# Kernel optimization log

Hardware: AMD Instinct MI355X
Metric: run time of the kernel (lower is better)

Reference implementation:

```python
import jax, jax.numpy as jnp
from jax import lax
import numpy as np

D_MODEL = 1024
BATCH = 2
SEQ = 8192
DEPTH = 2

N_BRANCH = 4
BRANCH_WIDTH = D_MODEL // 4
EPS = 1e-6
CONV_CH = BRANCH_WIDTH
CONV_K = 31
GLA_HEADS = 4
GLA_DV = BRANCH_WIDTH // GLA_HEADS
GLA_DK = GLA_DV // 2
GLA_RANK = 16
GLA_TAU = 16.0
GLA_CHUNK = 64
ATT_HEADS = 4
ATT_KV_HEADS = 2
ATT_HD = BRANCH_WIDTH // ATT_HEADS
ATT_GROUP = ATT_HEADS // ATT_KV_HEADS
WINDOW = 128
ATT_BLOCK = 128
ROPE_THETA = 500000.0
ROPE_DIM = ATT_HD // 4
POOL_WIDTHS = (2, 4, 8, 16)
POOL_GROUP = BRANCH_WIDTH // len(POOL_WIDTHS)
D_FF = 4 * D_MODEL

IN_SPLITS = (
    2 * CONV_CH,
    GLA_HEADS * GLA_DK,
    GLA_HEADS * GLA_DK,
    GLA_HEADS * GLA_DV,
    GLA_HEADS * GLA_DV,
    2 * GLA_RANK,
    ATT_HEADS * ATT_HD,
    ATT_KV_HEADS * ATT_HD,
    ATT_KV_HEADS * ATT_HD,
    len(POOL_WIDTHS) * POOL_GROUP,
    N_BRANCH * D_MODEL,
)
D_IN = int(sum(IN_SPLITS))
IN_OFFSETS = [int(o) for o in np.cumsum(IN_SPLITS)[:-1]]


def rms_norm(x, g):
    xf = x.astype(jnp.float32)
    y = xf * lax.rsqrt(jnp.mean(xf * xf, axis=-1, keepdims=True) + EPS)
    return (y * g.astype(jnp.float32)).astype(x.dtype)


def conv_module(glu, conv_w, conv_b, ln_g, ln_b):
    a, gate = jnp.split(glu, 2, axis=-1)
    u = a * jax.nn.sigmoid(gate)
    y = lax.conv_general_dilated(
        u, conv_w[:, None, :], window_strides=(1,),
        padding=[(CONV_K // 2, CONV_K // 2)],
        dimension_numbers=("NWC", "WIO", "NWC"),
        feature_group_count=CONV_CH) + conv_b
    yf = y.astype(jnp.float32)
    mu = jnp.mean(yf, axis=-1, keepdims=True)
    var = jnp.mean(jnp.square(yf - mu), axis=-1, keepdims=True)
    yf = (yf - mu) * lax.rsqrt(var + EPS) * ln_g.astype(jnp.float32) + ln_b.astype(jnp.float32)
    return jax.nn.silu(yf).astype(glu.dtype)


def gla_one_direction(q, k, v, logg):
    b_, t, h, dk = q.shape
    dv = v.shape[-1]
    n = t // GLA_CHUNK

    def chunks(a):
        return jnp.swapaxes(a.reshape(b_, n, GLA_CHUNK, h, a.shape[-1]), 0, 1)

    bcum = jnp.cumsum(logg.reshape(b_, n, GLA_CHUNK, h, dk), axis=2)
    bcum = jnp.swapaxes(bcum, 0, 1)
    mask = jnp.tril(jnp.ones((GLA_CHUNK, GLA_CHUNK), dtype=bool))[None, :, :, None, None]

    def step(state, inp):
        qc, kc, vc, bc = inp
        decay = jnp.exp(jnp.where(mask, bc[:, :, None] - bc[:, None, :], -jnp.inf))
        scores = jnp.einsum('bihd,bjhd,bijhd->bhij', qc, kc, decay)
        o = (jnp.einsum('bhij,bjhe->bihe', scores, vc)
             + jnp.einsum('bihd,bhde->bihe', qc * jnp.exp(bc), state))
        blast = bc[:, -1]
        state = (jnp.exp(blast)[..., None] * state
                 + jnp.einsum('bjhd,bjhe->bhde', kc * jnp.exp(blast[:, None] - bc), vc))
        return state, o

    s0 = jnp.zeros((b_, h, dk, dv), jnp.float32)
    _, o = lax.scan(step, s0, (chunks(q), chunks(k), chunks(v), bcum))
    return jnp.swapaxes(o, 0, 1).reshape(b_, t, h, dv)


def gla_branch(gq, gk, gv, gr, glr, w_up, b_up, norm_g):
    b_, t, _ = gq.shape
    f32 = jnp.float32
    q = gq.astype(f32).reshape(b_, t, GLA_HEADS, GLA_DK) * (GLA_DK ** -0.5)
    k = gk.astype(f32).reshape(b_, t, GLA_HEADS, GLA_DK)
    v = gv.astype(f32).reshape(b_, t, GLA_HEADS, GLA_DV)
    z = jnp.einsum('btsr,srk->btsk', glr.reshape(b_, t, 2, GLA_RANK), w_up) + b_up
    logg = (jax.nn.log_sigmoid(z.astype(f32)) / GLA_TAU).reshape(b_, t, 2, GLA_HEADS, GLA_DK)
    o_f = gla_one_direction(q, k, v, logg[:, :, 0])
    o_b = jnp.flip(gla_one_direction(jnp.flip(q, 1), jnp.flip(k, 1), jnp.flip(v, 1),
                                     jnp.flip(logg[:, :, 1], 1)), 1)
    o = o_f + o_b
    o = o * lax.rsqrt(jnp.mean(o * o, axis=-1, keepdims=True) + EPS)
    o = o * norm_g.astype(f32).reshape(GLA_HEADS, GLA_DV)
    o = o * jax.nn.silu(gr.astype(f32).reshape(b_, t, GLA_HEADS, GLA_DV))
    return o.reshape(b_, t, GLA_HEADS * GLA_DV).astype(gq.dtype)


def partial_rope(x, pos):
    half = ROPE_DIM // 2
    inv = 1.0 / (ROPE_THETA ** (jnp.arange(0, ROPE_DIM, 2, dtype=jnp.float32) / ROPE_DIM))
    ang = pos.astype(jnp.float32)[:, None] * inv[None, :]
    cos = jnp.cos(ang)[None, :, None, :]
    sin = jnp.sin(ang)[None, :, None, :]
    xf = x.astype(jnp.float32)
    x1, x2, rest = xf[..., :half], xf[..., half:ROPE_DIM], xf[..., ROPE_DIM:]
    return jnp.concatenate([x1 * cos - x2 * sin, x2 * cos + x1 * sin, rest], axis=-1)


def window_attention(q, k, v, sink):
    b_, t = q.shape[0], q.shape[1]
    n = t // ATT_BLOCK
    qb = q.reshape(b_, n, ATT_BLOCK, ATT_KV_HEADS, ATT_GROUP, ATT_HD)

    def key_windows(a):
        ap = jnp.pad(a, ((0, 0), (ATT_BLOCK, ATT_BLOCK), (0, 0), (0, 0)))
        ap = ap.reshape(b_, n + 2, ATT_BLOCK, ATT_KV_HEADS, ATT_HD)
        return jnp.concatenate([ap[:, :-2], ap[:, 1:-1], ap[:, 2:]], axis=2)

    kw = key_windows(k)
    vw = key_windows(v)
    s = jnp.einsum('bnqkgd,bnskd->bnkgqs', qb, kw) * (ATT_HD ** -0.5)
    qpos = jnp.arange(n)[:, None] * ATT_BLOCK + jnp.arange(ATT_BLOCK)[None, :]
    kpos = jnp.arange(n)[:, None] * ATT_BLOCK - ATT_BLOCK + jnp.arange(3 * ATT_BLOCK)[None, :]
    valid = ((kpos[:, None, :] >= 0) & (kpos[:, None, :] < t)
             & (jnp.abs(qpos[:, :, None] - kpos[:, None, :]) <= WINDOW))
    s = jnp.where(valid[None, :, None, None], s, -jnp.inf)
    sk = sink.astype(jnp.float32).reshape(1, 1, ATT_KV_HEADS, ATT_GROUP, 1, 1)
    m = jnp.maximum(jnp.max(s, axis=-1, keepdims=True), sk)
    p = jnp.exp(s - m)
    denom = jnp.sum(p, axis=-1, keepdims=True) + jnp.exp(sk - m)
    o = jnp.einsum('bnkgqs,bnskd->bnqkgd', p / denom, vw)
    return o.reshape(b_, t, ATT_HEADS * ATT_HD)


def attention_branch(aq, ak, av, sink):
    b_, t, _ = aq.shape
    pos = jnp.arange(t)
    q = partial_rope(aq.reshape(b_, t, ATT_HEADS, ATT_HD), pos)
    k = partial_rope(ak.reshape(b_, t, ATT_KV_HEADS, ATT_HD), pos)
    v = av.astype(jnp.float32).reshape(b_, t, ATT_KV_HEADS, ATT_HD)
    return window_attention(q, k, v, sink).astype(aq.dtype)


def pool_branch(u, pool_w, pool_scale):
    b_, t, c = u.shape
    uf = u.astype(jnp.float32)
    cs = jnp.concatenate([jnp.zeros((b_, 1, c), jnp.float32), jnp.cumsum(uf, axis=1)], axis=1)
    pos = jnp.arange(t)
    outs = []
    for g, w in enumerate(POOL_WIDTHS):
        sl = slice(g * POOL_GROUP, (g + 1) * POOL_GROUP)
        lo = jnp.clip(pos - w // 2, 0, t)
        hi = jnp.clip(pos + w // 2, 0, t)
        csg = cs[:, :, sl]
        mean = (jnp.take(csg, hi, axis=1) - jnp.take(csg, lo, axis=1)) / (hi - lo).astype(jnp.float32)[None, :, None]
        outs.append(mean - uf[:, :, sl])
    d = jnp.stack(outs, axis=2)
    y = jnp.einsum('btgc,gcd->btgd', d, pool_w.astype(jnp.float32)).reshape(b_, t, c)
    return (y * pool_scale.astype(jnp.float32)).astype(u.dtype)


def mixer(xn, w_in, conv_w, conv_b, conv_ln_g, conv_ln_b, gla_w_up, gla_b_up, gla_norm_g,
          attn_sink, pool_w, pool_scale, w_branch, w_out):
    b_, t, _ = xn.shape
    h = xn @ w_in
    glu, gq, gk, gv, gr, glr, aq, ak, av, pin, gate = jnp.split(h, IN_OFFSETS, axis=-1)
    ya = conv_module(glu, conv_w, conv_b, conv_ln_g, conv_ln_b)
    yb = gla_branch(gq, gk, gv, gr, glr, gla_w_up, gla_b_up, gla_norm_g)
    yc = attention_branch(aq, ak, av, attn_sink)
    yd = pool_branch(pin, pool_w, pool_scale)
    ys = jnp.stack([ya, yb, yc, yd], axis=2)
    proj = jnp.einsum('btnc,ncd->btnd', ys, w_branch)
    g = jax.nn.sigmoid(gate.reshape(b_, t, N_BRANCH, D_MODEL))
    merged = jnp.sum(g * proj, axis=2)
    return merged @ w_out


def setup_inputs(seed: int = 0) -> dict:
    key = jax.random.key(seed)
    ks = jax.random.split(key, 19)
    nrm = jax.random.normal
    f32 = jnp.float32
    L = DEPTH
    return {
        "x": nrm(ks[0], (BATCH, SEQ, D_MODEL), f32),
        "norm_mix_g": 1.0 + 0.02 * nrm(ks[1], (L, D_MODEL), f32),
        "w_in": nrm(ks[2], (L, D_MODEL, D_IN), f32) * D_MODEL ** -0.5,
        "conv_w": nrm(ks[3], (L, CONV_K, CONV_CH), f32) * CONV_K ** -0.5,
        "conv_b": 0.02 * nrm(ks[4], (L, CONV_CH), f32),
        "conv_ln_g": 1.0 + 0.02 * nrm(ks[5], (L, CONV_CH), f32),
        "conv_ln_b": 0.02 * nrm(ks[6], (L, CONV_CH), f32),
        "gla_w_up": nrm(ks[7], (L, 2, GLA_RANK, GLA_HEADS * GLA_DK), f32) * GLA_RANK ** -0.5,
        "gla_b_up": 0.01 * nrm(ks[8], (L, 2, GLA_HEADS * GLA_DK), f32),
        "gla_norm_g": 1.0 + 0.02 * nrm(ks[9], (L, GLA_HEADS * GLA_DV), f32),
        "attn_sink": 0.5 * nrm(ks[10], (L, ATT_HEADS), f32),
        "pool_w": nrm(ks[11], (L, len(POOL_WIDTHS), POOL_GROUP, POOL_GROUP), f32) * POOL_GROUP ** -0.5,
        "pool_scale": 1.0 + 0.02 * nrm(ks[12], (L, BRANCH_WIDTH), f32),
        "w_branch": nrm(ks[13], (L, N_BRANCH, BRANCH_WIDTH, D_MODEL), f32) * BRANCH_WIDTH ** -0.5,
        "w_out": nrm(ks[14], (L, D_MODEL, D_MODEL), f32) * D_MODEL ** -0.5,
        "norm_ffn_g": 1.0 + 0.02 * nrm(ks[15], (L, D_MODEL), f32),
        "w_ffn_up": nrm(ks[16], (L, D_MODEL, D_FF), f32) * D_MODEL ** -0.5,
        "w_ffn_down": nrm(ks[17], (L, D_FF, D_MODEL), f32) * D_FF ** -0.5,
        "final_norm_g": 1.0 + 0.02 * nrm(ks[18], (D_MODEL,), f32),
    }


def reference(x, norm_mix_g, w_in, conv_w, conv_b, conv_ln_g, conv_ln_b, gla_w_up, gla_b_up,
              gla_norm_g, attn_sink, pool_w, pool_scale, w_branch, w_out, norm_ffn_g,
              w_ffn_up, w_ffn_down, final_norm_g):
    for l in range(DEPTH):
        xn = rms_norm(x, norm_mix_g[l])
        x = x + mixer(xn, w_in[l], conv_w[l], conv_b[l], conv_ln_g[l], conv_ln_b[l],
                      gla_w_up[l], gla_b_up[l], gla_norm_g[l], attn_sink[l],
                      pool_w[l], pool_scale[l], w_branch[l], w_out[l])
        hn = rms_norm(x, norm_ffn_g[l])
        x = x + jnp.square(jax.nn.relu(hn @ w_ffn_up[l])) @ w_ffn_down[l]
    return rms_norm(x, final_norm_g)
```

## Files before the change

kernel.hip:

```cpp
#ifndef CPU_EMU
#include <hip/hip_runtime.h>
#include <cstdio>
#include <cstdint>
#endif
#ifndef SEQ_T
#define SEQ_T 8192
#endif
#ifndef PH_MASK
#define PH_MASK 0xffff
#endif
#ifndef REP_KIND
#define REP_KIND -1
#endif
#ifndef N_LAUNCH_MODE
#define N_LAUNCH_MODE 1
#endif

typedef unsigned short bf16_t;
typedef short bf16x8 __attribute__((ext_vector_type(8)));
typedef short s16x4 __attribute__((ext_vector_type(4)));
typedef float f32x4 __attribute__((ext_vector_type(4)));
typedef float f32x16 __attribute__((ext_vector_type(16)));
typedef unsigned u32x4 __attribute__((ext_vector_type(4)));
typedef unsigned u32x2 __attribute__((ext_vector_type(2)));
#ifdef CPU_EMU
#define DEVI static inline
#define DEVM inline
DEVI float ex2(float x) { return exp2f(x); }
DEVI float lg2(float x) { return log2f(x); }
DEVI float rcpf_(float x) { return 1.0f / x; }
DEVI float rsqf_(float x) { return 1.0f / sqrtf(x); }
DEVI f32x16 mfma32(bf16x8 a, bf16x8 b, f32x16 c) { return emu_mfma32(a, b, c); }
DEVI void wave_sync() { emu_wave->bar.wait(); }
DEVI int rfl(int x) { return x; }
#else
#define DEVI __device__ __forceinline__
#define DEVM __device__ __forceinline__
DEVI float ex2(float x) { return __builtin_amdgcn_exp2f(x); }
DEVI float lg2(float x) { return __builtin_amdgcn_logf(x); }
DEVI float rcpf_(float x) { return __builtin_amdgcn_rcpf(x); }
DEVI float rsqf_(float x) { return __builtin_amdgcn_rsqf(x); }
DEVI f32x16 mfma32(bf16x8 a, bf16x8 b, f32x16 c) { return __builtin_amdgcn_mfma_f32_32x32x16_bf16(a, b, c, 0, 0, 0); }
DEVI void wave_sync() { asm volatile("s_waitcnt lgkmcnt(0)" ::: "memory"); }
DEVI int rfl(int x) { return __builtin_amdgcn_readfirstlane(x); }
#endif
#ifdef CPU_EMU
DEVI int launder_tid() { return (int)threadIdx.x; }
#else
DEVI int launder_tid() { int t = threadIdx.x; asm volatile("" : "+v"(t)); return t; }
#endif
DEVI unsigned f2bf(float f) { unsigned u = __builtin_bit_cast(unsigned, f); return (u + 0x7fffu + ((u >> 16) & 1u)) >> 16; }
DEVI unsigned pk2(float lo, float hi) { return f2bf(lo) | (f2bf(hi) << 16); }
DEVI float bf2f(unsigned h) { return __builtin_bit_cast(float, h << 16); }
DEVI float bflo(unsigned w) { return __builtin_bit_cast(float, w << 16); }
DEVI float bfhi(unsigned w) { return __builtin_bit_cast(float, w & 0xffff0000u); }
constexpr float LOG2E = 1.4426950408889634f, LN2 = 0.6931471805599453f;
DEVI float sigmoidf_(float x) { return rcpf_(1.0f + ex2(-x * LOG2E)); }
DEVI float siluf_(float x) { return x * sigmoidf_(x); }
DEVI float logsigf_(float z) { const float a = fabsf(z); return fminf(z, 0.f) - LN2 * lg2(1.0f + ex2(-a * LOG2E)); }
DEVI float wave_sum(float v) {
#pragma unroll
    for (int o = 1; o < 64; o <<= 1) v += __shfl_xor(v, o);
    return v;
}

constexpr int BATCH = 2, SEQ = SEQ_T, M = BATCH * SEQ, D = 1024, DFF = 4096, NLAYER = 2;
constexpr int DIN_SRC = 6176;
constexpr int NHB = 2304, NGATE = 4096, NIN = NHB + NGATE;
constexpr int C_GLUA = 0, C_GLUG = 256, C_GQ = 512, C_GK = 640, C_GV = 768, C_GR = 1024, C_Z = 1280, C_AQ = 1536, C_AK = 1792, C_AV = 1920, C_PIN = 2048;
constexpr int SRC_GLR = 1280;
constexpr int NCH = SEQ / 64;
constexpr int NAB = SEQ / 128;
constexpr float EPS = 1e-6f;
constexpr int NTHREADS = 512, NWAVES = 8;
enum { I_X = 0, I_NMG, I_WIN, I_CW, I_CB, I_CLG, I_CLB, I_WUP, I_BUP, I_GNG, I_SINK, I_PW, I_PS, I_WBR, I_WOUT, I_NFG, I_WFU, I_WFD, I_FNG, N_INPUTS };
constexpr size_t al256(size_t x) { return (x + 255) & ~(size_t)255; }
constexpr size_t OFF_CTL = 0, CTL_BYTES = 1u << 20;
constexpr size_t SZ_WIN = (size_t)NIN * D * 2, SZ_WBR = (size_t)4 * D * 256 * 2, SZ_WOUT = (size_t)D * D * 2, SZ_WUP = (size_t)DFF * D * 2, SZ_WDN = (size_t)D * DFF * 2;
constexpr size_t OFF_WIN = OFF_CTL + CTL_BYTES, OFF_WBR = OFF_WIN + SZ_WIN, OFF_WOUT = OFF_WBR + SZ_WBR, OFF_WUP = OFF_WOUT + SZ_WOUT, OFF_WDN = OFF_WUP + SZ_WUP;
constexpr size_t OFF_ROPE = OFF_WDN + SZ_WDN, SZ_ROPE = al256((size_t)SEQ * 8 * 8);
constexpr size_t OFF_XN = OFF_ROPE + SZ_ROPE, SZ_ACT = al256((size_t)M * D * 2);
constexpr size_t OFF_Y = OFF_XN + SZ_ACT;
constexpr size_t OFF_BIG = OFF_Y + SZ_ACT;
constexpr size_t OFF_HB = OFF_BIG, SZ_HB = al256((size_t)M * NHB * 2);
constexpr size_t OFF_GU = OFF_HB + SZ_HB, SZ_GU = al256((size_t)BATCH * 4 * 2 * NCH * 2048 * 4);
constexpr size_t OFF_GD = OFF_GU + SZ_GU, SZ_GD = al256((size_t)BATCH * 4 * 2 * NCH * 32 * 4);
constexpr size_t OFF_G = OFF_BIG, SZ_G = al256((size_t)M * NGATE * 2);
constexpr size_t OFF_UP = OFF_BIG;
constexpr size_t WS_END = OFF_BIG + (SZ_G > SZ_HB + SZ_GU + SZ_GD ? SZ_G : SZ_HB + SZ_GU + SZ_GD);
static_assert(WS_END <= 268435456, "workspace map exceeds 256 MiB");

struct Args { const float* in[N_INPUTS]; float* out; unsigned char* ws; int ph_lo, ph_hi; };

enum { PH_WCONV = 0, PH_NORM1, PH_GEMM_IN, PH_MIX1, PH_MIX2, PH_MIX3, PH_GEMM_G, PH_GEMM_M, PH_GEMM_O, PH_NORM2, PH_GEMM_U, PH_GEMM_D, PH_PER_LAYER };
constexpr int PH_FINAL = NLAYER * PH_PER_LAYER, N_PHASES = PH_FINAL + 1;

DEVI void transpose_item(const float* W, int ldw, int K, bf16_t* WT, int k0, int src_n0, int dst_n0, float* scr, int lane) {
#pragma unroll 8
    for (int i = 0; i < 32; ++i) { const int kk = 2 * i + (lane >> 5); scr[kk * 33 + (lane & 31)] = W[(size_t)(k0 + kk) * ldw + src_n0 + (lane & 31)]; }
    wave_sync();
    const int c = lane & 7;
#pragma unroll
    for (int j = 0; j < 4; ++j) { const int n = (lane >> 3) + 8 * j; const float* s = scr + (8 * c) * 33 + n;
        u32x4 o; o.x = pk2(s[0 * 33], s[1 * 33]); o.y = pk2(s[2 * 33], s[3 * 33]); o.z = pk2(s[4 * 33], s[5 * 33]); o.w = pk2(s[6 * 33], s[7 * 33]);
        *(u32x4*)(WT + (size_t)(dst_n0 + n) * K + k0 + 8 * c) = o; }
    wave_sync();
}
DEVI void zfold_item(const float* Win, const float* wup, bf16_t* WT, int k0, int zc0  , float* scr, int lane) {
    const int s = zc0 >> 7, kc = (zc0 & 127) + (lane & 31);
    float wu[16];
#pragma unroll
    for (int r = 0; r < 16; ++r) wu[r] = wup[(s * 16 + r) * 128 + kc];
    for (int i = 0; i < 32; ++i) { const int kk = 2 * i + (lane >> 5); const float* g = Win + (size_t)(k0 + kk) * DIN_SRC + SRC_GLR + s * 16; float a = 0.f;
#pragma unroll
        for (int r = 0; r < 16; ++r) a += g[r] * wu[r];
        scr[kk * 33 + (lane & 31)] = a; }
    wave_sync();
    const int c = lane & 7;
#pragma unroll
    for (int j = 0; j < 4; ++j) { const int n = (lane >> 3) + 8 * j; const float* sp = scr + (8 * c) * 33 + n;
        u32x4 o; o.x = pk2(sp[0 * 33], sp[1 * 33]); o.y = pk2(sp[2 * 33], sp[3 * 33]); o.z = pk2(sp[4 * 33], sp[5 * 33]); o.w = pk2(sp[6 * 33], sp[7 * 33]);
        *(u32x4*)(WT + (size_t)(C_Z + zc0 + n) * D + k0 + 8 * c) = o; }
    wave_sync();
}
DEVI void rope_entry(int pos, int i, float& c, float& s) {
    const double inv[8] = {1.0, 0.19392274474868576, 0.03760603093086393, 0.007292664737217109, 0.001414213562373095, 0.0002742481756762073, 5.318295896944988e-05, 1.031338537721246e-05};
    double iv = inv[0];
#pragma unroll
    for (int k = 1; k < 8; ++k) iv = (i == k) ? inv[k] : iv;
    double rev = (double)pos * iv * 0.15915494309189535; rev -= __builtin_rint(rev);
    double q4 = rev * 4.0; const double qn = __builtin_rint(q4); const double t = (q4 - qn) * 1.5707963267948966;
    const double t2 = t * t;
    double sp = t * (1.0 + t2 * (-1.0 / 6 + t2 * (1.0 / 120 + t2 * (-1.0 / 5040 + t2 * (1.0 / 362880 + t2 * (-1.0 / 39916800 + t2 * (1.0 / 6227020800.0)))))));
    double cp = 1.0 + t2 * (-0.5 + t2 * (1.0 / 24 + t2 * (-1.0 / 720 + t2 * (1.0 / 40320 + t2 * (-1.0 / 3628800 + t2 * (1.0 / 479001600.0))))));
    const int qi = ((int)qn) & 3;
    const double cs = (qi == 0) ? cp : (qi == 1) ? -sp : (qi == 2) ? -cp : sp;
    const double sn = (qi == 0) ? sp : (qi == 1) ? cp : (qi == 2) ? -sp : -cp;
    c = (float)cs; s = (float)sn;
}
DEVI void phase_wconv(const Args& a, unsigned char* lds, int layer) {
    const int tid = launder_tid(), lane = tid & 63, wave = rfl(tid >> 6);
    float* scr = (float*)(lds + wave * 8448);
    const int gw = blockIdx.x * NWAVES + wave, NGW = gridDim.x * NWAVES;
    const float* Win = a.in[I_WIN] + (size_t)layer * D * DIN_SRC; const float* wup = a.in[I_WUP] + (size_t)layer * 2 * 16 * 128;
    const float* Wbr = a.in[I_WBR] + (size_t)layer * 4 * 256 * D; const float* Wout = a.in[I_WOUT] + (size_t)layer * D * D;
    const float* Wfu = a.in[I_WFU] + (size_t)layer * D * DFF; const float* Wfd = a.in[I_WFD] + (size_t)layer * DFF * D;
    bf16_t* WIN_T = (bf16_t*)(a.ws + OFF_WIN); bf16_t* WBR_T = (bf16_t*)(a.ws + OFF_WBR); bf16_t* WOUT_T = (bf16_t*)(a.ws + OFF_WOUT);
    bf16_t* WUP_T = (bf16_t*)(a.ws + OFF_WUP); bf16_t* WDN_T = (bf16_t*)(a.ws + OFF_WDN);
    constexpr int I_IN = (D / 64) * (NIN / 32), I_BR = 4 * (256 / 64) * (D / 32), I_OUT = (D / 64) * (D / 32), I_UP = (D / 64) * (DFF / 32), I_DN = (DFF / 64) * (D / 32);
    constexpr int NITEMS = I_IN + I_BR + I_OUT + I_UP + I_DN;
    for (int it = gw; it < NITEMS; it += NGW) {
        int r = it;
        if (r < I_IN) { const int nblk = NIN / 32, kb = r / nblk, nb = r % nblk, n0 = nb * 32;
            if (n0 >= C_Z && n0 < C_AQ) zfold_item(Win, wup, WIN_T, kb * 64, n0 - C_Z, scr, lane);
            else transpose_item(Win, DIN_SRC, D, WIN_T, kb * 64, n0 < C_Z ? n0 : n0 - 224, n0, scr, lane);
            continue; } r -= I_IN;
        if (r < I_BR) { const int br = r / (I_BR / 4), q = r % (I_BR / 4), nblk = D / 32, kb = q / nblk, nb = q % nblk;
            transpose_item(Wbr + (size_t)br * 256 * D, D, 256, WBR_T + (size_t)br * D * 256, kb * 64, nb * 32, nb * 32, scr, lane); continue; } r -= I_BR;
        if (r < I_OUT) { const int nblk = D / 32, kb = r / nblk, nb = r % nblk; transpose_item(Wout, D, D, WOUT_T, kb * 64, nb * 32, nb * 32, scr, lane); continue; } r -= I_OUT;
        if (r < I_UP) { const int nblk = DFF / 32, kb = r / nblk, nb = r % nblk; transpose_item(Wfu, DFF, D, WUP_T, kb * 64, nb * 32, nb * 32, scr, lane); continue; } r -= I_UP;
        { const int nblk = D / 32, kb = r / nblk, nb = r % nblk; transpose_item(Wfd, D, DFF, WDN_T, kb * 64, nb * 32, nb * 32, scr, lane); }
    }
    if (layer == 0) { float* rope = (float*)(a.ws + OFF_ROPE);
        for (int e = blockIdx.x * NTHREADS + tid; e < SEQ * 8; e += gridDim.x * NTHREADS) { float c, s; rope_entry(e >> 3, e & 7, c, s); rope[2 * e] = c; rope[2 * e + 1] = s; } }
}

DEVI void phase_rmsnorm_bf16(const float* x, const float* g, bf16_t* out) {
    const int tid = launder_tid(), lane = tid & 63, wave = rfl(tid >> 6);
    const int gw = blockIdx.x * NWAVES + wave, NGW = gridDim.x * NWAVES;
    f32x4 gv[4];
#pragma unroll
    for (int j = 0; j < 4; ++j) gv[j] = *(const f32x4*)(g + 4 * lane + 256 * j);
    for (int m = gw; m < M; m += NGW) {
        const f32x4* xr = (const f32x4*)(x + (size_t)m * D) + lane; f32x4 v[4]; float s = 0.f;
#pragma unroll
        for (int j = 0; j < 4; ++j) { v[j] = xr[64 * j]; s += (v[j].x * v[j].x + v[j].y * v[j].y) + (v[j].z * v[j].z + v[j].w * v[j].w); }
        const float rstd = rsqf_(wave_sum(s) * (1.f / D) + EPS);
        u32x2* o8 = (u32x2*)(out + (size_t)m * D) + lane;
#pragma unroll
        for (int j = 0; j < 4; ++j) { u32x2 w; w.x = pk2(v[j].x * rstd * gv[j].x, v[j].y * rstd * gv[j].y); w.y = pk2(v[j].z * rstd * gv[j].z, v[j].w * rstd * gv[j].w); o8[64 * j] = w; }
    }
}
DEVI void phase_rmsnorm_f32_inplace(float* x, const float* g) {
    const int tid = launder_tid(), lane = tid & 63, wave = rfl(tid >> 6);
    const int gw = blockIdx.x * NWAVES + wave, NGW = gridDim.x * NWAVES;
    f32x4 gv[4];
#pragma unroll
    for (int j = 0; j < 4; ++j) gv[j] = *(const f32x4*)(g + 4 * lane + 256 * j);
    for (int m = gw; m < M; m += NGW) {
        f32x4* xr = (f32x4*)(x + (size_t)m * D) + lane; f32x4 v[4]; float s = 0.f;
#pragma unroll
        for (int j = 0; j < 4; ++j) { v[j] = xr[64 * j]; s += (v[j].x * v[j].x + v[j].y * v[j].y) + (v[j].z * v[j].z + v[j].w * v[j].w); }
        const float rstd = rsqf_(wave_sum(s) * (1.f / D) + EPS);
#pragma unroll
        for (int j = 0; j < 4; ++j) xr[64 * j] = v[j] * rstd * gv[j];
    }
}

DEVI void conv_item(const Args& a, unsigned char* lds, int layer, int item) {
    const int tid = launder_tid(), lane = tid & 63, wave = rfl(tid >> 6), c = tid & 255, hf = tid >> 8;
    const int b = item / (SEQ / 32), t0 = (item % (SEQ / 32)) * 32;
    const bf16_t* HB = (const bf16_t*)(a.ws + OFF_HB); bf16_t* Y = (bf16_t*)(a.ws + OFF_Y);
    float* u = (float*)lds; float* y = u + 62 * 256;
    for (int r = hf; r < 62; r += 2) { const int t = t0 - 15 + r; float v = 0.f;
        if (t >= 0 && t < SEQ) { const bf16_t* hp = HB + (size_t)(b * SEQ + t) * NHB; v = bf2f(hp[C_GLUA + c]) * sigmoidf_(bf2f(hp[C_GLUG + c])); }
        u[r * 256 + c] = v; }
    float w[31];
    const float* cw = a.in[I_CW] + (size_t)layer * 31 * 256;
#pragma unroll
    for (int k = 0; k < 31; ++k) w[k] = cw[k * 256 + c];
    const float bias = a.in[I_CB][layer * 256 + c];
    __syncthreads();
    for (int i = 0; i < 16; ++i) { const int tt = hf * 16 + i; float acc = bias;
#pragma unroll
        for (int k = 0; k < 31; ++k) acc += u[(tt + k) * 256 + c] * w[k];
        y[tt * 256 + c] = acc; }
    __syncthreads();
    const f32x4 lg = *(const f32x4*)(a.in[I_CLG] + layer * 256 + 4 * lane), lb = *(const f32x4*)(a.in[I_CLB] + layer * 256 + 4 * lane);
#pragma unroll
    for (int i = 0; i < 4; ++i) { const int tt = wave * 4 + i; f32x4 v = *(const f32x4*)(y + tt * 256 + 4 * lane);
        const float mu = wave_sum((v.x + v.y) + (v.z + v.w)) * (1.f / 256); v = v - mu;
        const float var = wave_sum((v.x * v.x + v.y * v.y) + (v.z * v.z + v.w * v.w)) * (1.f / 256); const float rstd = rsqf_(var + EPS);
        v = v * rstd * lg + lb;
        u32x2 o; o.x = pk2(siluf_(v.x), siluf_(v.y)); o.y = pk2(siluf_(v.z), siluf_(v.w));
        *(u32x2*)(Y + (size_t)(b * SEQ + t0 + tt) * D + 0 + 4 * lane) = o; }
    __syncthreads();
}
DEVI void pool_item(const Args& a, unsigned char* lds, int layer, int item) {
    const int tid = launder_tid(), c = tid & 255, hf = tid >> 8;
    const int b = item / (SEQ / 32), t0 = (item % (SEQ / 32)) * 32;
    const bf16_t* HB = (const bf16_t*)(a.ws + OFF_HB); bf16_t* Y = (bf16_t*)(a.ws + OFF_Y);
    float* u = (float*)lds; float* d = u + 48 * 256;
    for (int r = hf; r < 48; r += 2) { const int t = t0 - 8 + r; float v = 0.f;
        if (t >= 0 && t < SEQ) v = bf2f(HB[(size_t)(b * SEQ + t) * NHB + C_PIN + c]);
        u[r * 256 + c] = v; }
    const int e = tid & 63, g = (tid >> 6) & 3;
    const float* pwp = a.in[I_PW] + ((size_t)layer * 4 + g) * 64 * 64 + e;
    const float psc = a.in[I_PS][layer * 256 + g * 64 + e];
    __syncthreads();
    { const int gg = c >> 6, hw = 1 << gg;
      for (int i = 0; i < 16; ++i) { const int tt = hf * 16 + i, t = t0 + tt; const int lo = (t - hw) < 0 ? 0 : (t - hw), hi = (t + hw) > SEQ ? SEQ : (t + hw);
          float s = 0.f; for (int p = lo; p < hi; ++p) s += u[(p - t0 + 8) * 256 + c];
          d[tt * 256 + c] = s / (float)(hi - lo) - u[(tt + 8) * 256 + c]; } }
    __syncthreads();
    { float acc[16];
#pragma unroll
      for (int i = 0; i < 16; ++i) acc[i] = 0.f;
      const float* dp = d + hf * 16 * 256 + g * 64;
#pragma unroll 4
      for (int cc = 0; cc < 64; ++cc) { const float wv = pwp[cc * 64];
#pragma unroll
          for (int i = 0; i < 16; ++i) acc[i] += dp[i * 256 + cc] * wv; }
#pragma unroll
      for (int i = 0; i < 16; ++i) Y[(size_t)(b * SEQ + t0 + hf * 16 + i) * D + 768 + g * 64 + e] = (bf16_t)f2bf(acc[i] * psc); }
    __syncthreads();
}
DEVI int crow(int r, int hi) { return (r & 3) + 8 * (r >> 2) + 4 * hi; }
constexpr int KS_LD = 72, VT_LD = 388;
DEVI void attn_item(const Args& a, unsigned char* lds, int layer, int item) {
    const int tid = launder_tid(), lane = tid & 63, wave = rfl(tid >> 6);
    const int b = item / (2 * NAB), kv = (item / NAB) & 1, n = item % NAB;
    const bf16_t* HB = (const bf16_t*)(a.ws + OFF_HB); bf16_t* Y = (bf16_t*)(a.ws + OFF_Y); const float* rope = (const float*)(a.ws + OFF_ROPE);
    bf16_t* Ks = (bf16_t*)lds; bf16_t* Vt = Ks + 384 * KS_LD;
    const int kbase = n * 128 - 128;
    for (int e = tid; e < 384 * 8; e += NTHREADS) { const int wr = e >> 3, c8 = e & 7, kpos = kbase + wr;
        u32x4 kw = (u32x4){0u, 0u, 0u, 0u}, vw = (u32x4){0u, 0u, 0u, 0u};
        if (kpos >= 0 && kpos < SEQ) { const bf16_t* hp = HB + (size_t)(b * SEQ + kpos) * NHB;
            kw = *(const u32x4*)(hp + C_AK + kv * 64 + c8 * 8); vw = *(const u32x4*)(hp + C_AV + kv * 64 + c8 * 8);
            if (c8 < 2) { const u32x4 pw = *(const u32x4*)(hp + C_AK + kv * 64 + (c8 ^ 1) * 8); const float sg = c8 ? 1.f : -1.f; const float* rp = rope + (size_t)kpos * 16;
                float o[8];
#pragma unroll
                for (int j = 0; j < 4; ++j) { const float m0 = bflo(kw[j]), m1 = bfhi(kw[j]), p0 = bflo(pw[j]), p1 = bfhi(pw[j]);
                    o[2 * j] = m0 * rp[4 * j] + sg * p0 * rp[4 * j + 1]; o[2 * j + 1] = m1 * rp[4 * j + 2] + sg * p1 * rp[4 * j + 3]; }
                kw = (u32x4){pk2(o[0], o[1]), pk2(o[2], o[3]), pk2(o[4], o[5]), pk2(o[6], o[7])}; } }
        *(u32x4*)(Ks + wr * KS_LD + c8 * 8) = kw;
#pragma unroll
        for (int j = 0; j < 4; ++j) { Vt[(c8 * 8 + 2 * j) * VT_LD + wr] = (bf16_t)(vw[j] & 0xffffu); Vt[(c8 * 8 + 2 * j + 1) * VT_LD + wr] = (bf16_t)(vw[j] >> 16); } }
    const int g = wave >> 2, hq = kv * 2 + g, q0l = (wave & 3) * 32, ql = lane & 31, hi = lane >> 5, qpos = n * 128 + q0l + ql;
    bf16x8 qf[4];
    { const bf16_t* qp = HB + (size_t)(b * SEQ + qpos) * NHB + C_AQ + hq * 64 + hi * 8; const float* rp = rope + (size_t)qpos * 16; const float sg = hi ? 1.f : -1.f;
#pragma unroll
      for (int ds = 0; ds < 4; ++ds) { const u32x4 w = *(const u32x4*)(qp + ds * 16); float v[8];
#pragma unroll
          for (int j = 0; j < 4; ++j) { v[2 * j] = bflo(w[j]); v[2 * j + 1] = bfhi(w[j]); }
          if (ds == 0) {
#pragma unroll
              for (int j = 0; j < 8; ++j) { const float p = __shfl_xor(v[j], 32); v[j] = v[j] * rp[2 * j] + sg * p * rp[2 * j + 1]; } }
          u32x4 o = (u32x4){pk2(v[0] * 0.125f, v[1] * 0.125f), pk2(v[2] * 0.125f, v[3] * 0.125f), pk2(v[4] * 0.125f, v[5] * 0.125f), pk2(v[6] * 0.125f, v[7] * 0.125f)};
          qf[ds] = __builtin_bit_cast(bf16x8, o); } }
    __syncthreads();
    float m2 = a.in[I_SINK][layer * 4 + hq] * LOG2E, l_own = hi ? 0.f : 1.f;
    f32x16 o0 = {}, o1 = {};
    for (int kt = 0; kt < 9; ++kt) {
        const int wb = q0l + 32 * kt, kpos0 = kbase + wb;
        if (kpos0 < 0 || kpos0 >= SEQ) continue;
        f32x16 s = {};
#pragma unroll
        for (int ds = 0; ds < 4; ++ds) { const bf16x8 kf = *(const bf16x8*)(Ks + (wb + ql) * KS_LD + ds * 16 + hi * 8); s = mfma32(kf, qf[ds], s); }
        float mt = -INFINITY;
#pragma unroll
        for (int r = 0; r < 16; ++r) { const int kin = crow(r, hi); float v = s[r] * LOG2E;
            if (kt == 0 && kin < ql) v = -INFINITY;
            if (kt == 8 && kin > ql) v = -INFINITY;
            s[r] = v; mt = fmaxf(mt, v); }
        mt = fmaxf(mt, __shfl_xor(mt, 32));
        const float mn = fmaxf(m2, mt), alpha = ex2(m2 - mn); m2 = mn;
        float ps = 0.f;
#pragma unroll
        for (int r = 0; r < 16; ++r) { s[r] = ex2(s[r] - mn); ps += s[r]; }
        l_own = l_own * alpha + ps;
#pragma unroll
        for (int r = 0; r < 16; ++r) { o0[r] *= alpha; o1[r] *= alpha; }
        bf16x8 pb[2];
#pragma unroll
        for (int sI = 0; sI < 2; ++sI) { u32x4 w = (u32x4){pk2(s[8 * sI + 0], s[8 * sI + 1]), pk2(s[8 * sI + 2], s[8 * sI + 3]), pk2(s[8 * sI + 4], s[8 * sI + 5]), pk2(s[8 * sI + 6], s[8 * sI + 7])}; pb[sI] = __builtin_bit_cast(bf16x8, w); }
#pragma unroll
        for (int sI = 0; sI < 2; ++sI) {
            const bf16_t* v0 = Vt + (size_t)ql * VT_LD + wb + 16 * sI + 4 * hi;
            const s16x4 a0 = *(const s16x4*)(v0), a1 = *(const s16x4*)(v0 + 8), c0 = *(const s16x4*)(v0 + 32 * VT_LD), c1 = *(const s16x4*)(v0 + 32 * VT_LD + 8);
            o0 = mfma32((bf16x8){a0[0], a0[1], a0[2], a0[3], a1[0], a1[1], a1[2], a1[3]}, pb[sI], o0);
            o1 = mfma32((bf16x8){c0[0], c0[1], c0[2], c0[3], c1[0], c1[1], c1[2], c1[3]}, pb[sI], o1); }
    }
    const float linv = 1.0f / (l_own + __shfl_xor(l_own, 32));
    bf16_t* yp = Y + (size_t)(b * SEQ + qpos) * D + 512 + hq * 64 + 4 * hi;
#pragma unroll
    for (int g4 = 0; g4 < 4; ++g4) {
        u32x2 w0, w1; w0.x = pk2(o0[4 * g4] * linv, o0[4 * g4 + 1] * linv); w0.y = pk2(o0[4 * g4 + 2] * linv, o0[4 * g4 + 3] * linv);
        w1.x = pk2(o1[4 * g4] * linv, o1[4 * g4 + 1] * linv); w1.y = pk2(o1[4 * g4 + 2] * linv, o1[4 * g4 + 3] * linv);
        *(u32x2*)(yp + 8 * g4) = w0; *(u32x2*)(yp + 32 + 8 * g4) = w1; }
    __syncthreads();
}
DEVI void gla_prep(const Args& a, int layer, const bf16_t* hrow0, int h, int t, bool act, float* tot4  , float (&bcum)[16], float& total) {
    const int d = t & 31, dir = (t >> 5) & 1, seg = t >> 6;
    const float bu = a.in[I_BUP][(size_t)layer * 256 + dir * 128 + h * 32 + d];
    float lg[16];
    const bf16_t* zp = hrow0 + (size_t)(seg * 16) * NHB + C_Z + dir * 128 + h * 32 + d;
#pragma unroll
// ... 52 lines not shown
}
DEVI void gla_scan(const Args& a) {
    float* GU = (float*)(a.ws + OFF_GU); const float* GD = (const float*)(a.ws + OFF_GD);
    constexpr int TOTAL = BATCH * 4 * 2 * 2048, UNR = (NCH % 16 == 0) ? 16 : 4;
    const int tid = launder_tid(); if (tid >= 128) return;
    for (int eid = blockIdx.x * 128 + tid; eid < TOTAL; eid += gridDim.x * 128) {
        const int seq = eid >> 11, de = eid & 2047, d = de & 31, dir = seq & 1; float S = 0.f;
        for (int s0 = 0; s0 < NCH; s0 += UNR) { float u[UNR], dc[UNR];
#pragma unroll
            for (int k = 0; k < UNR; ++k) { const int c = dir ? NCH - 1 - (s0 + k) : s0 + k; u[k] = GU[((size_t)seq * NCH + c) * 2048 + de]; dc[k] = GD[((size_t)seq * NCH + c) * 32 + d]; }
#pragma unroll
            for (int k = 0; k < UNR; ++k) { const int c = dir ? NCH - 1 - (s0 + k) : s0 + k; GU[((size_t)seq * NCH + c) * 2048 + de] = S; S = dc[k] * S + u[k]; } }
    }
}
constexpr int GZ_HALF = 10240 + 10240 + 9216 + 10240 + 1024 + 512;
DEVI void gla_z_pair(const Args& a, unsigned char* lds, int layer, int pair) {
    const int tid = launder_tid(), lane = tid & 63, wave = rfl(tid >> 6), hf = wave >> 2, t = tid & 255, w4 = wave & 3;
    constexpr int N_GZ = BATCH * NCH * 4;
    const int item = pair * 2 + hf; const bool act = item < N_GZ; const int it_ = act ? item : 0;
    const int h = it_ & 3, c = (it_ >> 2) % NCH, b = it_ / (4 * NCH);
    const bf16_t* hrow0 = (const bf16_t*)(a.ws + OFF_HB) + (size_t)(b * SEQ + c * 64) * NHB;
    unsigned char* base = lds + hf * GZ_HALF;
    bf16_t* Qs = (bf16_t*)base; bf16_t* Ks = (bf16_t*)(base + 10240); bf16_t* Vt = (bf16_t*)(base + 20480); bf16_t* St = (bf16_t*)(base + 29696);
    float* tot4 = (float*)(base + 39936); float* rsum = (float*)(base + 40960);
    float bc[16], total;
    gla_stage_vt(hrow0, h, t, act, Vt);
    { const float* GU = (const float*)(a.ws + OFF_GU);
      for (int e4 = t; e4 < 1024; e4 += 256) { const int dir = e4 >> 9, ed = (e4 & 511) * 4, e = ed >> 5, d0 = ed & 31;
          f32x4 s = {}; if (act) s = *(const f32x4*)(GU + ((size_t)((b * 4 + h) * 2 + dir) * NCH + c) * 2048 + ed);
          u32x2 w; w.x = pk2(s[0], s[1]); w.y = pk2(s[2], s[3]); *(u32x2*)(St + (dir * 64 + e) * GQ_LD + d0) = w; } }
    gla_prep(a, layer, hrow0, h, t, act, tot4, bc, total);
    { const int d = t & 31, dir = (t >> 5) & 1, seg = t >> 6;
      const bf16_t* qp = hrow0 + (size_t)(seg * 16) * NHB + C_GQ + h * 32 + d; const bf16_t* kp = qp + (C_GK - C_GQ);
#pragma unroll
      for (int jj = 0; jj < 16; ++jj) { const float q = act ? bf2f(qp[(size_t)jj * NHB]) * 0.17677669529663687f : 0.f, k = act ? bf2f(kp[(size_t)jj * NHB]) : 0.f; const float bb = bc[jj] * LOG2E;
          Qs[(dir * 64 + seg * 16 + jj) * GQ_LD + d] = (bf16_t)f2bf(q * ex2(bb)); Ks[(dir * 64 + seg * 16 + jj) * GQ_LD + d] = (bf16_t)f2bf(k * ex2(-bb)); } }
    __syncthreads();
    const int itl = w4 & 1, et = w4 >> 1, r32 = lane & 31, hi = lane >> 5;
    bf16x8 qf[2][2];
#pragma unroll
    for (int dir = 0; dir < 2; ++dir)
#pragma unroll
        for (int ks = 0; ks < 2; ++ks) qf[dir][ks] = *(const bf16x8*)(Qs + (dir * 64 + itl * 32 + r32) * GQ_LD + ks * 16 + hi * 8);
    f32x16 o = {};
#pragma unroll
    for (int jt = 0; jt < 2; ++jt) {
        f32x16 xa = {};
        if (jt == itl) { f32x16 xf = {}, xb = {};
#pragma unroll
            for (int ks = 0; ks < 2; ++ks) { xf = mfma32(*(const bf16x8*)(Ks + (jt * 32 + r32) * GQ_LD + ks * 16 + hi * 8), qf[0][ks], xf);
                                             xb = mfma32(*(const bf16x8*)(Ks + (64 + jt * 32 + r32) * GQ_LD + ks * 16 + hi * 8), qf[1][ks], xb); }
#pragma unroll
            for (int r = 0; r < 16; ++r) { const int jl = crow(r, hi); xa[r] = (jl <= r32 ? xf[r] : 0.f) + (jl >= r32 ? xb[r] : 0.f); } }
        else { const int dir = jt < itl ? 0 : 1;
#pragma unroll
            for (int ks = 0; ks < 2; ++ks) xa = mfma32(*(const bf16x8*)(Ks + (dir * 64 + jt * 32 + r32) * GQ_LD + ks * 16 + hi * 8), qf[dir][ks], xa); }
#pragma unroll
        for (int s = 0; s < 2; ++s) { const u32x4 w = (u32x4){pk2(xa[8 * s + 0], xa[8 * s + 1]), pk2(xa[8 * s + 2], xa[8 * s + 3]), pk2(xa[8 * s + 4], xa[8 * s + 5]), pk2(xa[8 * s + 6], xa[8 * s + 7])};
            const bf16_t* vp = Vt + (et * 32 + r32) * GVT_LD + jt * 32 + 16 * s + 4 * hi; const s16x4 a0 = *(const s16x4*)vp, a1 = *(const s16x4*)(vp + 8);
            o = mfma32((bf16x8){a0[0], a0[1], a0[2], a0[3], a1[0], a1[1], a1[2], a1[3]}, __builtin_bit_cast(bf16x8, w), o); } }
#pragma unroll
    for (int dir = 0; dir < 2; ++dir)
#pragma unroll
        for (int ks = 0; ks < 2; ++ks) o = mfma32(*(const bf16x8*)(St + (dir * 64 + et * 32 + r32) * GQ_LD + ks * 16 + hi * 8), qf[dir][ks], o);
    float ss = 0.f;
#pragma unroll
    for (int r = 0; r < 16; ++r) ss += o[r] * o[r];
    ss += __shfl_xor(ss, 32);
    if (hi == 0) rsum[et * 64 + itl * 32 + r32] = ss;
    __syncthreads();
    if (act) { const int il = itl * 32 + r32; const float rstd = rsqf_((rsum[il] + rsum[64 + il]) * (1.f / 64.f) + EPS);
        const bf16_t* grp = hrow0 + (size_t)il * NHB + C_GR + h * 64 + et * 32 + 4 * hi; const float* ngp = a.in[I_GNG] + layer * 256 + h * 64 + et * 32 + 4 * hi;
        bf16_t* yp = (bf16_t*)(a.ws + OFF_Y) + (size_t)(b * SEQ + c * 64 + il) * D + 256 + h * 64 + et * 32 + 4 * hi;
#pragma unroll
        for (int g4 = 0; g4 < 4; ++g4) { const u32x2 gw = *(const u32x2*)(grp + 8 * g4); const f32x4 ng = *(const f32x4*)(ngp + 8 * g4);
            u32x2 w; w.x = pk2(o[4 * g4] * rstd * ng[0] * siluf_(bflo(gw.x)), o[4 * g4 + 1] * rstd * ng[1] * siluf_(bfhi(gw.x)));
            w.y = pk2(o[4 * g4 + 2] * rstd * ng[2] * siluf_(bflo(gw.y)), o[4 * g4 + 3] * rstd * ng[3] * siluf_(bfhi(gw.y)));
            *(u32x2*)(yp + 8 * g4) = w; } }
    __syncthreads();
}
DEVI void phase_mix1(const Args& a, unsigned char* lds, int layer) {
    constexpr int N_ATT = BATCH * 2 * NAB, N_CONV = BATCH * (SEQ / 32), N_POOL = N_CONV, N_GXP = BATCH * NCH * 4 / 2, N_ALL = N_ATT + N_CONV + N_POOL + N_GXP;
    for (int it = blockIdx.x; it < N_ALL; it += gridDim.x) { int r = it;
        if (r < N_ATT) { attn_item(a, lds, layer, r); continue; } r -= N_ATT;
        if (r < N_CONV) { conv_item(a, lds, layer, r); continue; } r -= N_CONV;
        if (r < N_POOL) { pool_item(a, lds, layer, r); continue; } r -= N_POOL;
        gla_x_pair(a, lds, layer, r); }
}
DEVI void phase_mix3(const Args& a, unsigned char* lds, int layer) {
    constexpr int N_GZP = BATCH * NCH * 4 / 2;
    for (int it = blockIdx.x; it < N_GZP; it += gridDim.x) gla_z_pair(a, lds, layer, it);
}

namespace pg8 {
constexpr int BM = 256, BK = 64, HALF = 128, HTB = HALF * BK * 2, STAGE_BYTES = 8 * HTB, NXCD = 8, WGM = 8;
DEVI int lds_byte(int r, int c) { const int st = (r >> 4) * 2 + (c >> 5), rr = r & 15, cc = c & 31, ob = rr * 64 + cc * 2; return st * 1024 + (ob ^ (((ob >> 9) & 1) << 5)); }
DEVI void stage_rc(int b, int& R, int& C) { const int st = b / 1024, sb = b % 1024, swz = sb ^ (((sb >> 9) & 1) << 5); R = (st >> 1) * 16 + swz / 64; C = (st & 1) * 32 + (swz % 64) / 2; }
DEVI int perm32(int rho) { const int n = rho >> 4, i = rho & 15; return 8 * (i >> 2) + 4 * n + (i & 3); }
struct Unit { int pm, pn, br; };
struct Gemm { const bf16_t* A; const bf16_t* Bt; int K, lda, ldb; size_t a_br, b_br; };
struct StaticOrder {
    int nM, nN, nwg, G, c;
    DEVM void init(int Mr, int N, int G_, int c_) { nM = Mr / BM; nN = N / BM; nwg = nM * nN; G = G_; c = c_; }
    DEVM bool tile(long L, Unit& u) const {
        if (L >= nwg) return false;
        int wgid = (int)L; { const int q = nwg / NXCD, r = nwg % NXCD, xcd = wgid % NXCD, off = wgid / NXCD; wgid = (xcd < r ? xcd * (q + 1) : r * (q + 1) + (xcd - r) * q) + off; }
        const int nig = WGM * nN, gid = wgid / nig, fm = gid * WGM, gsz = (nM - fm) < WGM ? (nM - fm) : WGM;
        u.pm = fm + ((wgid % nig) % gsz); u.pn = (wgid % nig) / gsz; u.br = 0; return true;
    }
    DEVM bool next(int i, Unit& u) const { return tile((long)i * G + c, u); }
};
struct BranchOrder : StaticOrder {
    DEVM bool next(int i, Unit& u) const { if (!tile((long)(i >> 2) * G + c, u)) return false; u.br = i & 3; return true; }
};
template <int ACT  > struct EpiBf16 {
    static constexpr bool PERM = true;
    bf16_t* O; int ldc;
    DEVM void operator()(const f32x4 (&acc)[2][2][4][2], const Unit& u, int wr, int wc, int fr, int fq) const {
        const int row0 = u.pm * BM + wr * 64 + fr, col0 = u.pn * BM + wc * 32 + 8 * fq;
#pragma unroll
        for (int ai = 0; ai < 2; ++ai)
#pragma unroll
            for (int m = 0; m < 4; ++m) { bf16_t* rowp = O + (size_t)(row0 + ai * HALF + m * 16) * ldc + col0;
#pragma unroll
                for (int bj = 0; bj < 2; ++bj) { f32x4 v0 = acc[ai][bj][m][0], v1 = acc[ai][bj][m][1];
                    if (ACT == 1) {
#pragma unroll
                        for (int q = 0; q < 4; ++q) { v0[q] = sigmoidf_(v0[q]); v1[q] = sigmoidf_(v1[q]); } }
                    if (ACT == 2) {
#pragma unroll
                        for (int q = 0; q < 4; ++q) { const float r0 = fmaxf(v0[q], 0.f), r1 = fmaxf(v1[q], 0.f); v0[q] = r0 * r0; v1[q] = r1 * r1; } }
                    u32x4 w; w.x = pk2(v0[0], v0[1]); w.y = pk2(v0[2], v0[3]); w.z = pk2(v1[0], v1[1]); w.w = pk2(v1[2], v1[3]);
                    *(u32x4*)(rowp + bj * HALF) = w; } }
    }
};
struct EpiMerge {
    static constexpr bool PERM = true;
    bf16_t* O; const bf16_t* G;
    DEVM void operator()(const f32x4 (&acc)[2][2][4][2], const Unit& u, int wr, int wc, int fr, int fq) const {
        const int row0 = u.pm * BM + wr * 64 + fr, col0 = u.pn * BM + wc * 32 + 8 * fq;
#pragma unroll
        for (int ai = 0; ai < 2; ++ai)
#pragma unroll
            for (int m = 0; m < 4; ++m) { const size_t row = (size_t)(row0 + ai * HALF + m * 16); bf16_t* rowp = O + row * D + col0; const bf16_t* gp = G + row * NGATE + u.br * D + col0;
#pragma unroll
                for (int bj = 0; bj < 2; ++bj) { const f32x4 v0 = acc[ai][bj][m][0], v1 = acc[ai][bj][m][1];
                    const u32x4 gw = *(const u32x4*)(gp + bj * HALF);
                    float o[8] = {v0[0] * bflo(gw.x), v0[1] * bfhi(gw.x), v0[2] * bflo(gw.y), v0[3] * bfhi(gw.y), v1[0] * bflo(gw.z), v1[1] * bfhi(gw.z), v1[2] * bflo(gw.w), v1[3] * bfhi(gw.w)};
                    if (u.br != 0) { const u32x4 pw = *(const u32x4*)(rowp + bj * HALF);
                        o[0] += bflo(pw.x); o[1] += bfhi(pw.x); o[2] += bflo(pw.y); o[3] += bfhi(pw.y); o[4] += bflo(pw.z); o[5] += bfhi(pw.z); o[6] += bflo(pw.w); o[7] += bfhi(pw.w); }
                    u32x4 w; w.x = pk2(o[0], o[1]); w.y = pk2(o[2], o[3]); w.z = pk2(o[4], o[5]); w.w = pk2(o[6], o[7]);
                    *(u32x4*)(rowp + bj * HALF) = w; }
#ifndef CPU_EMU
                asm volatile("" ::: "memory");
#endif
            }
    }
};
struct EpiResF32 {
    static constexpr bool PERM = false;
    const float* base; float* out;
    DEVM void operator()(const f32x4 (&acc)[2][2][4][2], const Unit& u, int wr, int wc, int fr, int fq) const {
        const int row0 = u.pm * BM + wr * 64 + fr, col0 = u.pn * BM + wc * 32 + 4 * fq;
#pragma unroll
        for (int ai = 0; ai < 2; ++ai)
#pragma unroll
            for (int m = 0; m < 4; ++m) { const size_t off = (size_t)(row0 + ai * HALF + m * 16) * D + col0;
#pragma unroll
                for (int bj = 0; bj < 2; ++bj)
#pragma unroll
                    for (int n = 0; n < 2; ++n) { const f32x4 bs = *(const f32x4*)(base + off + bj * HALF + n * 16); *(f32x4*)(out + off + bj * HALF + n * 16) = bs + acc[ai][bj][m][n]; } }
    }
};
#ifndef CPU_EMU
// ... 241 lines not shown
```

Measured before the change: 1.802 ms.

## Vectorize conv/pool loads, register-block depthwise conv, use MFMA for pool group linear

New measurement: 1.702 ms. 5.5% less time.

```diff
diff --git a/kernel.hip b/kernel.hip
--- a/kernel.hip
+++ b/kernel.hip
@@ -8,6 +8,9 @@
 #endif
 #ifndef PH_MASK
 #define PH_MASK 0xffff
+#endif
+#ifndef REP_ITEM
+#define REP_ITEM -1
 #endif
 #ifndef REP_KIND
 #define REP_KIND -1
@@ -79,7 +82,8 @@
 constexpr size_t SZ_WIN = (size_t)NIN * D * 2, SZ_WBR = (size_t)4 * D * 256 * 2, SZ_WOUT = (size_t)D * D * 2, SZ_WUP = (size_t)DFF * D * 2, SZ_WDN = (size_t)D * DFF * 2;
 constexpr size_t OFF_WIN = OFF_CTL + CTL_BYTES, OFF_WBR = OFF_WIN + SZ_WIN, OFF_WOUT = OFF_WBR + SZ_WBR, OFF_WUP = OFF_WOUT + SZ_WOUT, OFF_WDN = OFF_WUP + SZ_WUP;
 constexpr size_t OFF_ROPE = OFF_WDN + SZ_WDN, SZ_ROPE = al256((size_t)SEQ * 8 * 8);
-constexpr size_t OFF_XN = OFF_ROPE + SZ_ROPE, SZ_ACT = al256((size_t)M * D * 2);
+constexpr size_t OFF_PWT = OFF_ROPE + SZ_ROPE, SZ_PWT = 4 * 64 * 64 * 2;
+constexpr size_t OFF_XN = OFF_PWT + SZ_PWT, SZ_ACT = al256((size_t)M * D * 2);
 constexpr size_t OFF_Y = OFF_XN + SZ_ACT;
 constexpr size_t OFF_BIG = OFF_Y + SZ_ACT;
 constexpr size_t OFF_HB = OFF_BIG, SZ_HB = al256((size_t)M * NHB * 2);
@@ -161,6 +165,8 @@
         if (r < I_UP) { const int nblk = DFF / 32, kb = r / nblk, nb = r % nblk; transpose_item(Wfu, DFF, D, WUP_T, kb * 64, nb * 32, nb * 32, scr, lane); continue; } r -= I_UP;
         { const int nblk = D / 32, kb = r / nblk, nb = r % nblk; transpose_item(Wfd, D, DFF, WDN_T, kb * 64, nb * 32, nb * 32, scr, lane); }
     }
+    { bf16_t* PWT = (bf16_t*)(a.ws + OFF_PWT); const float* pw = a.in[I_PW] + (size_t)layer * 4 * 64 * 64;
+      for (int e = blockIdx.x * NTHREADS + tid; e < 4 * 64 * 64; e += gridDim.x * NTHREADS) { const int g = e >> 12, ee = (e >> 6) & 63, c = e & 63; PWT[e] = (bf16_t)f2bf(pw[(g * 64 + c) * 64 + ee]); } }
     if (layer == 0) { float* rope = (float*)(a.ws + OFF_ROPE);
         for (int e = blockIdx.x * NTHREADS + tid; e < SEQ * 8; e += gridDim.x * NTHREADS) { float c, s; rope_entry(e >> 3, e & 7, c, s); rope[2 * e] = c; rope[2 * e + 1] = s; } }
 }
@@ -202,19 +208,27 @@
     const int b = item / (SEQ / 32), t0 = (item % (SEQ / 32)) * 32;
     const bf16_t* HB = (const bf16_t*)(a.ws + OFF_HB); bf16_t* Y = (bf16_t*)(a.ws + OFF_Y);
     float* u = (float*)lds; float* y = u + 62 * 256;
-    for (int r = hf; r < 62; r += 2) { const int t = t0 - 15 + r; float v = 0.f;
-        if (t >= 0 && t < SEQ) { const bf16_t* hp = HB + (size_t)(b * SEQ + t) * NHB; v = bf2f(hp[C_GLUA + c]) * sigmoidf_(bf2f(hp[C_GLUG + c])); }
-        u[r * 256 + c] = v; }
+    for (int e = tid; e < 62 * 32; e += NTHREADS) { const int r = e >> 5, c8 = e & 31, t = t0 - 15 + r; f32x4 o0 = {}, o1 = {};
+        if (t >= 0 && t < SEQ) { const bf16_t* hp = HB + (size_t)(b * SEQ + t) * NHB + c8 * 8; const u32x4 av = *(const u32x4*)(hp + C_GLUA), gv = *(const u32x4*)(hp + C_GLUG);
+            o0 = (f32x4){bflo(av.x) * sigmoidf_(bflo(gv.x)), bfhi(av.x) * sigmoidf_(bfhi(gv.x)), bflo(av.y) * sigmoidf_(bflo(gv.y)), bfhi(av.y) * sigmoidf_(bfhi(gv.y))};
+            o1 = (f32x4){bflo(av.z) * sigmoidf_(bflo(gv.z)), bfhi(av.z) * sigmoidf_(bfhi(gv.z)), bflo(av.w) * sigmoidf_(bflo(gv.w)), bfhi(av.w) * sigmoidf_(bfhi(gv.w))}; }
+        *(f32x4*)(u + r * 256 + c8 * 8) = o0; *(f32x4*)(u + r * 256 + c8 * 8 + 4) = o1; }
     float w[31];
     const float* cw = a.in[I_CW] + (size_t)layer * 31 * 256;
 #pragma unroll
     for (int k = 0; k < 31; ++k) w[k] = cw[k * 256 + c];
     const float bias = a.in[I_CB][layer * 256 + c];
     __syncthreads();
-    for (int i = 0; i < 16; ++i) { const int tt = hf * 16 + i; float acc = bias;
-#pragma unroll
-        for (int k = 0; k < 31; ++k) acc += u[(tt + k) * 256 + c] * w[k];
-        y[tt * 256 + c] = acc; }
+    { float acc[16];
+#pragma unroll
+      for (int i = 0; i < 16; ++i) acc[i] = bias;
+      const float* up = u + hf * 16 * 256 + c;
+#pragma unroll
+      for (int r = 0; r < 46; ++r) { const float v = up[r * 256];
+#pragma unroll
+          for (int i = 0; i < 16; ++i) if (r - i >= 0 && r - i <= 30) acc[i] += v * w[r - i]; }
+#pragma unroll
+      for (int i = 0; i < 16; ++i) y[(hf * 16 + i) * 256 + c] = acc[i]; }
     __syncthreads();
     const f32x4 lg = *(const f32x4*)(a.in[I_CLG] + layer * 256 + 4 * lane), lb = *(const f32x4*)(a.in[I_CLB] + layer * 256 + 4 * lane);
 #pragma unroll
@@ -226,33 +240,29 @@
         *(u32x2*)(Y + (size_t)(b * SEQ + t0 + tt) * D + 0 + 4 * lane) = o; }
     __syncthreads();
 }
+constexpr int PD_LD = 264;
 DEVI void pool_item(const Args& a, unsigned char* lds, int layer, int item) {
-    const int tid = launder_tid(), c = tid & 255, hf = tid >> 8;
+    const int tid = launder_tid(), lane = tid & 63, wave = rfl(tid >> 6), c = tid & 255, hf = tid >> 8;
     const int b = item / (SEQ / 32), t0 = (item % (SEQ / 32)) * 32;
     const bf16_t* HB = (const bf16_t*)(a.ws + OFF_HB); bf16_t* Y = (bf16_t*)(a.ws + OFF_Y);
-    float* u = (float*)lds; float* d = u + 48 * 256;
-    for (int r = hf; r < 48; r += 2) { const int t = t0 - 8 + r; float v = 0.f;
-        if (t >= 0 && t < SEQ) v = bf2f(HB[(size_t)(b * SEQ + t) * NHB + C_PIN + c]);
-        u[r * 256 + c] = v; }
-    const int e = tid & 63, g = (tid >> 6) & 3;
-    const float* pwp = a.in[I_PW] + ((size_t)layer * 4 + g) * 64 * 64 + e;
-    const float psc = a.in[I_PS][layer * 256 + g * 64 + e];
+    float* u = (float*)lds; bf16_t* ds = (bf16_t*)(u + 48 * 256);
+    for (int e = tid; e < 48 * 32; e += NTHREADS) { const int r = e >> 5, c8 = e & 31, t = t0 - 8 + r; f32x4 o0 = {}, o1 = {};
+        if (t >= 0 && t < SEQ) { const u32x4 v = *(const u32x4*)(HB + (size_t)(b * SEQ + t) * NHB + C_PIN + c8 * 8);
+            o0 = (f32x4){bflo(v.x), bfhi(v.x), bflo(v.y), bfhi(v.y)}; o1 = (f32x4){bflo(v.z), bfhi(v.z), bflo(v.w), bfhi(v.w)}; }
+        *(f32x4*)(u + r * 256 + c8 * 8) = o0; *(f32x4*)(u + r * 256 + c8 * 8 + 4) = o1; }
     __syncthreads();
     { const int gg = c >> 6, hw = 1 << gg;
       for (int i = 0; i < 16; ++i) { const int tt = hf * 16 + i, t = t0 + tt; const int lo = (t - hw) < 0 ? 0 : (t - hw), hi = (t + hw) > SEQ ? SEQ : (t + hw);
           float s = 0.f; for (int p = lo; p < hi; ++p) s += u[(p - t0 + 8) * 256 + c];
-          d[tt * 256 + c] = s / (float)(hi - lo) - u[(tt + 8) * 256 + c]; } }
-    __syncthreads();
-    { float acc[16];
-#pragma unroll
-      for (int i = 0; i < 16; ++i) acc[i] = 0.f;
-      const float* dp = d + hf * 16 * 256 + g * 64;
-#pragma unroll 4
-      for (int cc = 0; cc < 64; ++cc) { const float wv = pwp[cc * 64];
-#pragma unroll
-          for (int i = 0; i < 16; ++i) acc[i] += dp[i * 256 + cc] * wv; }
-#pragma unroll
-      for (int i = 0; i < 16; ++i) Y[(size_t)(b * SEQ + t0 + hf * 16 + i) * D + 768 + g * 64 + e] = (bf16_t)f2bf(acc[i] * psc); }
+          ds[tt * PD_LD + c] = (bf16_t)f2bf(s / (float)(hi - lo) - u[(tt + 8) * 256 + c]); } }
+    __syncthreads();
+    { const int g = wave >> 1, et = wave & 1, r32 = lane & 31, hi = lane >> 5; const bf16_t* PWT = (const bf16_t*)(a.ws + OFF_PWT);
+      f32x16 acc = {};
+#pragma unroll
+      for (int ks = 0; ks < 4; ++ks) { const bf16x8 af = *(const bf16x8*)(PWT + (size_t)(g * 64 + et * 32 + r32) * 64 + ks * 16 + hi * 8), bfr = *(const bf16x8*)(ds + r32 * PD_LD + g * 64 + ks * 16 + hi * 8); acc = mfma32(af, bfr, acc); }
+      const float* psp = a.in[I_PS] + layer * 256 + g * 64 + et * 32 + 4 * hi; bf16_t* yp = Y + (size_t)(b * SEQ + t0 + r32) * D + 768 + g * 64 + et * 32 + 4 * hi;
+#pragma unroll
+      for (int g4 = 0; g4 < 4; ++g4) { const f32x4 ps = *(const f32x4*)(psp + 8 * g4); u32x2 w; w.x = pk2(acc[4 * g4] * ps[0], acc[4 * g4 + 1] * ps[1]); w.y = pk2(acc[4 * g4 + 2] * ps[2], acc[4 * g4 + 3] * ps[3]); *(u32x2*)(yp + 8 * g4) = w; } }
     __syncthreads();
 }
 DEVI int crow(int r, int hi) { return (r & 3) + 8 * (r >> 2) + 4 * hi; }
@@ -471,14 +481,14 @@
 DEVI void phase_mix1(const Args& a, unsigned char* lds, int layer) {
     constexpr int N_ATT = BATCH * 2 * NAB, N_CONV = BATCH * (SEQ / 32), N_POOL = N_CONV, N_GXP = BATCH * NCH * 4 / 2, N_ALL = N_ATT + N_CONV + N_POOL + N_GXP;
     for (int it = blockIdx.x; it < N_ALL; it += gridDim.x) { int r = it;
-        if (r < N_ATT) { attn_item(a, lds, layer, r); continue; } r -= N_ATT;
-        if (r < N_CONV) { conv_item(a, lds, layer, r); continue; } r -= N_CONV;
-        if (r < N_POOL) { pool_item(a, lds, layer, r); continue; } r -= N_POOL;
-        gla_x_pair(a, lds, layer, r); }
+        if (r < N_ATT) { for (int q_ = 0; q_ < (REP_ITEM == 0 ? 2 : 1); ++q_) attn_item(a, lds, layer, r); continue; } r -= N_ATT;
+        if (r < N_CONV) { for (int q_ = 0; q_ < (REP_ITEM == 1 ? 2 : 1); ++q_) conv_item(a, lds, layer, r); continue; } r -= N_CONV;
+        if (r < N_POOL) { for (int q_ = 0; q_ < (REP_ITEM == 2 ? 2 : 1); ++q_) pool_item(a, lds, layer, r); continue; } r -= N_POOL;
+        for (int q_ = 0; q_ < (REP_ITEM == 3 ? 2 : 1); ++q_) gla_x_pair(a, lds, layer, r); }
 }
 DEVI void phase_mix3(const Args& a, unsigned char* lds, int layer) {
     constexpr int N_GZP = BATCH * NCH * 4 / 2;
-    for (int it = blockIdx.x; it < N_GZP; it += gridDim.x) gla_z_pair(a, lds, layer, it);
+    for (int it = blockIdx.x; it < N_GZP; it += gridDim.x) for (int q_ = 0; q_ < (REP_ITEM == 4 ? 2 : 1); ++q_) gla_z_pair(a, lds, layer, it);
 }
 
 namespace pg8 {
```
